# Kernel optimization log

Measured on AMD Instinct MI355X. Metric: run time of the kernel, lower is better.

Reference implementation:

```python
import math
import jax, jax.numpy as jnp
from jax import lax

D_MODEL = 1024
BATCH = 4
SEQ = 8192
DEPTH = 4

GRID_W = 64
CTX_LEN = 256
N_EVEN = (DEPTH + 1) // 2
N_ODD = DEPTH // 2

D_CONV = 256
CONV_WIDTH = 3
RWKV_HEADS = 12
RWKV_HD = 64
D_RWKV = RWKV_HEADS * RWKV_HD
LORA_DECAY = 64
LORA_A = 64
LORA_G = 128
RWKV_COLS = 3 * D_RWKV + 2 * LORA_DECAY + 2 * LORA_A + LORA_G
D_IN_EVEN = 3 * D_CONV + RWKV_COLS
DECAY_SCALE = math.exp(-0.5)
GN_EPS = 64e-5
DIFF_HEADS = 6
DIFF_HD = 64
DIFF_VD = 2 * DIFF_HD
D_DIFF = DIFF_HEADS * DIFF_VD
AXIS_DIM = DIFF_HD // 2
ROPE_BASE = 10000.0
Q_BLOCK = 128
GMLP_GROUPS = 4
D_GMLP = 256
GMLP_GD = D_GMLP // GMLP_GROUPS
GMLP_CHUNK = 128
D_IN_ODD = 3 * D_DIFF + 2 * D_GMLP
N_EXPERTS = 16
EC_FACTOR = 2
D_EXPERT = 2048
ALPHA = (2.0 * DEPTH) ** 0.25
BETA = (8.0 * DEPTH) ** -0.25
LN_EPS = 1e-5
RMS_EPS = 1e-5


def layer_norm(x, g, b, eps=LN_EPS):
    xf = x.astype(jnp.float32)
    mu = jnp.mean(xf, axis=-1, keepdims=True)
    var = jnp.mean(jnp.square(xf - mu), axis=-1, keepdims=True)
    return ((xf - mu) * lax.rsqrt(var + eps)).astype(x.dtype) * g + b


def rms_norm(x, g):
    xf = x.astype(jnp.float32)
    return (xf * lax.rsqrt(jnp.mean(jnp.square(xf), axis=-1, keepdims=True) + RMS_EPS)).astype(x.dtype) * g


def shift_prev(u):
    return jnp.pad(u, ((0, 0), (1, 0), (0, 0)))[:, :-1]


def shift_next(u):
    return jnp.pad(u, ((0, 0), (0, 1), (0, 0)))[:, 1:]


def short_conv_mixer(p, conv_w):
    bg, cg, xin = jnp.split(p, 3, axis=-1)
    u = cg * xin
    return bg * (conv_w[0] * shift_prev(u) + conv_w[1] * u + conv_w[2] * shift_next(u))


def rwkv_features(p, shift_mu, decay_up, decay_0, a_up, a_0, g_up, k_xi, k_alpha):
    B, T, _ = p.shape
    H, K = RWKV_HEADS, RWKV_HD
    p = p + shift_mu * (0.5 * (shift_prev(p) + shift_next(p)) - p)
    r, k, v, dd, da, dg = jnp.split(
        p, [D_RWKV, 2 * D_RWKV, 3 * D_RWKV, 3 * D_RWKV + 2 * LORA_DECAY,
            3 * D_RWKV + 2 * LORA_DECAY + 2 * LORA_A], axis=-1)
    dd = dd.reshape(B, T, 2, LORA_DECAY)
    da = da.reshape(B, T, 2, LORA_A)
    w = jnp.exp(-DECAY_SCALE * jax.nn.sigmoid(decay_0 + jnp.einsum("btdr,drc->btdc", jnp.tanh(dd), decay_up)))
    a = jax.nn.sigmoid(a_0 + jnp.einsum("btdr,drc->btdc", da, a_up))
    g = jax.nn.sigmoid(dg) @ g_up
    kk = (k * k_xi).reshape(B, T, H, K)
    kk = kk * lax.rsqrt(jnp.sum(jnp.square(kk.astype(jnp.float32)), axis=-1, keepdims=True) + 1e-12).astype(kk.dtype)
    w = w.reshape(B, T, 2, H, K)
    a = a.reshape(B, T, 2, H, K)
    k_rep = k.reshape(B, T, 1, H, K) * (1.0 + (a - 1.0) * k_alpha.reshape(H, K))
    return (r.reshape(B, T, H, K), w, kk, a, k_rep, v.reshape(B, T, H, K), g)


def wkv_scan(s0, feats, d, reverse):
    r, w, kk, a, k_rep, v, _ = feats

    def step(s, inp):
        r_t, w_t, kk_t, a_t, k_t, v_t = inp
        sa = jnp.einsum("bhvk,bhk->bhv", s, kk_t)
        s = (s * w_t[:, :, None, :] - sa[..., None] * (kk_t * a_t)[:, :, None, :]
             + v_t[..., None] * k_t[:, :, None, :])
        return s, jnp.einsum("bhvk,bhk->bhv", s, r_t)

    xs = tuple(jnp.swapaxes(z, 0, 1).astype(jnp.float32)
               for z in (r, w[:, :, d], kk, a[:, :, d], k_rep[:, :, d], v))
    s_final, ys = lax.scan(step, s0, xs, reverse=reverse)
    return s_final, jnp.swapaxes(ys, 0, 1)


def rwkv_output(y, feats, r_bonus, gn_g, gn_b):
    r, _, _, _, k_rep, v, g = feats
    B, T = r.shape[:2]
    H, K = RWKV_HEADS, RWKV_HD
    yn = layer_norm(y.astype(r.dtype), gn_g.reshape(H, K), gn_b.reshape(H, K), eps=GN_EPS)
    bonus = jnp.sum(r * jnp.mean(k_rep, axis=2) * r_bonus.reshape(H, K), axis=-1, keepdims=True) * v
    return g * (yn + bonus).reshape(B, T, D_RWKV)


def rwkv_mixer(pc, px, shift_mu, decay_up, decay_0, a_up, a_0, g_up, k_xi, k_alpha,
               r_bonus, gn_g, gn_b, ctx_out):
    fc = rwkv_features(pc, shift_mu, decay_up, decay_0, a_up, a_0, g_up, k_xi, k_alpha)
    fx = rwkv_features(px, shift_mu, decay_up, decay_0, a_up, a_0, g_up, k_xi, k_alpha)
    B = px.shape[0]
    y_c, y_x = [], []
    for d, rev in ((0, False), (1, True)):
        s0 = jnp.zeros((B, RWKV_HEADS, RWKV_HD, RWKV_HD), jnp.float32)
        s_ctx, yc_d = wkv_scan(s0, fc, d, rev)
        _, yx_d = wkv_scan(s_ctx, fx, d, rev)
        y_c.append(yc_d)
        y_x.append(yx_d)
    out_x = rwkv_output(y_x[0] + y_x[1], fx, r_bonus, gn_g, gn_b)
    out_c = rwkv_output(y_c[0] + y_c[1], fc, r_bonus, gn_g, gn_b) if ctx_out else None
    return out_c, out_x


def even_mixer(hc, hx, w_in, w_out, conv_w, shift_mu, decay_up, decay_0, a_up, a_0, g_up,
               k_xi, k_alpha, r_bonus, gn_g, gn_b, ctx_out):
    px = hx @ w_in
    pc = hc @ (w_in if ctx_out else w_in[:, 3 * D_CONV:])
    rw_c_in = pc[..., 3 * D_CONV:] if ctx_out else pc
    rw_c, rw_x = rwkv_mixer(rw_c_in, px[..., 3 * D_CONV:], shift_mu, decay_up, decay_0, a_up, a_0,
                            g_up, k_xi, k_alpha, r_bonus, gn_g, gn_b, ctx_out)
    yx = jnp.concatenate([short_conv_mixer(px[..., :3 * D_CONV], conv_w), rw_x], axis=-1) @ w_out
    yc = None
    if ctx_out:
        yc = jnp.concatenate([short_conv_mixer(pc[..., :3 * D_CONV], conv_w), rw_c], axis=-1) @ w_out
    return yc, yx


def axial_rope_tables(T):
    rows = T // GRID_W
    row = jnp.repeat(jnp.arange(rows), GRID_W).astype(jnp.float32)
    col = jnp.tile(jnp.arange(GRID_W), rows).astype(jnp.float32)
    inv = ROPE_BASE ** (-jnp.arange(0, AXIS_DIM, 2, dtype=jnp.float32) / AXIS_DIM)
    ang_r = row[:, None] * inv
    ang_c = col[:, None] * inv
    return jnp.cos(ang_r), jnp.sin(ang_r), jnp.cos(ang_c), jnp.sin(ang_c)


def rotate(x, cos, sin):
    x1, x2 = jnp.split(x, 2, axis=-1)
    cos = cos[None, :, None, None, :].astype(x.dtype)
    sin = sin[None, :, None, None, :].astype(x.dtype)
    return jnp.concatenate([x1 * cos - x2 * sin, x1 * sin + x2 * cos], axis=-1)


def axial_rope(x, tables):
    cr, sr, cc, sc = tables
    return jnp.concatenate([rotate(x[..., :AXIS_DIM], cr, sr), rotate(x[..., AXIS_DIM:], cc, sc)], axis=-1)


def diff_attn(q, k, v, lam):
    s = jnp.einsum("bhmqd,bhmkd->bhmqk", q, k).astype(jnp.float32) * (DIFF_HD ** -0.5)
    p = jax.nn.softmax(s, axis=-1)
    pd = (p[:, :, 0] - lam * p[:, :, 1]).astype(v.dtype)
    return jnp.einsum("bhqk,bhkv->bhqv", pd, v)


def diff_attention_mixer(qc, kc, vc, qx, kx, vx, lam_q1, lam_k1, lam_q2, lam_k2, subln_g, lam_init):
    B, T, _ = qx.shape
    tables = axial_rope_tables(T)

    def split_qk(z):
        return z.reshape(B, z.shape[1], DIFF_HEADS, 2, DIFF_HD)

    def to_bhm(z):
        return jnp.transpose(z, (0, 2, 3, 1, 4))

    def v_heads(z):
        return jnp.transpose(z.reshape(B, z.shape[1], DIFF_HEADS, DIFF_VD), (0, 2, 1, 3))

    def head_norm(o):
        return (rms_norm(o, subln_g) * (1.0 - lam_init)).reshape(B, o.shape[1], D_DIFF)

    lam = (jnp.exp(jnp.sum(lam_q1 * lam_k1).astype(jnp.float32))
           - jnp.exp(jnp.sum(lam_q2 * lam_k2).astype(jnp.float32)) + lam_init)
    kc_h, vc_h = to_bhm(split_qk(kc)), v_heads(vc)
    qx_h = to_bhm(axial_rope(split_qk(qx), tables))
    k_all = jnp.concatenate([kc_h, to_bhm(axial_rope(split_qk(kx), tables))], axis=3)
    v_all = jnp.concatenate([vc_h, v_heads(vx)], axis=2)
    nb = T // Q_BLOCK
    q_blocks = jnp.moveaxis(qx_h.reshape(B, DIFF_HEADS, 2, nb, Q_BLOCK, DIFF_HD), 3, 0)
    o_blocks = lax.map(lambda qb: diff_attn(qb, k_all, v_all, lam), q_blocks)
    out_x = head_norm(jnp.transpose(o_blocks, (1, 0, 3, 2, 4)).reshape(B, T, DIFF_HEADS, DIFF_VD))
    out_c = None
    if qc is not None:
        o_c = diff_attn(to_bhm(split_qk(qc)), kc_h, vc_h, lam)
        out_c = head_norm(jnp.transpose(o_c, (0, 2, 1, 3)))
    return out_c, out_x


def chunk_gmlp(p, ln_g, ln_b, ws, bs):
    B, T, _ = p.shape
    u, v = jnp.split(jax.nn.gelu(p, approximate=False), 2, axis=-1)
    v = layer_norm(v, ln_g, ln_b).reshape(B, T // GMLP_CHUNK, GMLP_CHUNK, GMLP_GROUPS, GMLP_GD)
    mixed = jnp.einsum("gpq,bnqgc->bnpgc", ws, v) + jnp.transpose(bs)[None, None, :, :, None]
    return u * mixed.reshape(B, T, D_GMLP)


def odd_mixer(hc, hx, w_in, w_out, lam_q1, lam_k1, lam_q2, lam_k2, subln_g,
              gmlp_ln_g, gmlp_ln_b, gmlp_ws, gmlp_bs, lam_init, ctx_out):
    px = hx @ w_in
    qx, kx, vx, gx = jnp.split(px, [D_DIFF, 2 * D_DIFF, 3 * D_DIFF], axis=-1)
    if ctx_out:
        qc, kc, vc, gc = jnp.split(hc @ w_in, [D_DIFF, 2 * D_DIFF, 3 * D_DIFF], axis=-1)
    else:
        kc, vc = jnp.split(hc @ w_in[:, D_DIFF:3 * D_DIFF], 2, axis=-1)
        qc, gc = None, None
    att_c, att_x = diff_attention_mixer(qc, kc, vc, qx, kx, vx, lam_q1, lam_k1, lam_q2, lam_k2,
                                        subln_g, lam_init)
    yx = jnp.concatenate([att_x, chunk_gmlp(gx, gmlp_ln_g, gmlp_ln_b, gmlp_ws, gmlp_bs)], axis=-1) @ w_out
    yc = None
    if ctx_out:
        yc = jnp.concatenate([att_c, chunk_gmlp(gc, gmlp_ln_g, gmlp_ln_b, gmlp_ws, gmlp_bs)], axis=-1) @ w_out
    return yc, yx


def expert_choice_ffn(h, w_router, w_e1, w_e3, w_e2):
    B, T, _ = h.shape
    cap = EC_FACTOR * T // N_EXPERTS
    aff = jax.nn.softmax(jnp.einsum("btd,de->bte", h, w_router).astype(jnp.float32), axis=-1)
    gate, idx = lax.top_k(jnp.swapaxes(aff, 1, 2), cap)
# ... rest of the reference not shown
```

## Files before the change

kernel.hip:

```cpp
#include <hip/hip_runtime.h>
#include <cstdio>
#include <cstdint>
#include <cmath>

#ifndef MK_MULTI
#define MK_MULTI 0
#endif
#ifndef CHUNKED_SCAN
#define CHUNKED_SCAN 1
#endif

#define GAS __attribute__((address_space(1)))
#define LAS __attribute__((address_space(3)))
typedef unsigned short bf16_t;
typedef short bf16x8 __attribute__((ext_vector_type(8)));
typedef float f32x4 __attribute__((ext_vector_type(4)));
typedef float f32x2 __attribute__((ext_vector_type(2)));
typedef float f32x16 __attribute__((ext_vector_type(16)));
typedef unsigned u32x4 __attribute__((ext_vector_type(4)));
typedef unsigned u32x2 __attribute__((ext_vector_type(2)));
typedef __bf16 bf16x2_t __attribute__((ext_vector_type(2)));

constexpr int NB = 4, TT = 8192, DM = 1024, NLAT = NB * TT, CTXL = 256, NCTX = NB * CTXL, MROWS = NLAT + NCTX;
constexpr int DEPTH = 4;
// ... 287 lines not shown
#pragma unroll
                for (int bj = 0; bj < 2; ++bj)
#pragma unroll
                    for (int n = 0; n < 2; ++n) { const f32x4 v = acc[ai][bj][m][n]; u32x2 o; o.x = pk2(v[0], v[1]); o.y = pk2(v[2], v[3]); *(u32x2*)(rowp + bj * HALF + n * 16) = o; } }
    }
};
struct EpiOdd {
    bf16_t* P; bf16_t* Q; bf16_t* KA; const float* rope;
    __device__ __forceinline__ void operator()(const f32x4 (&acc)[2][2][4][2], const Unit& u, int wr, int wc, int fr, int fq) const {
        const int row0 = u.pm * BM + wr * 64 + fr, col0 = u.pn * BM + wc * 32 + 4 * fq;
        if (u.pn >= 6) {
#pragma unroll
            for (int ai = 0; ai < 2; ++ai)
#pragma unroll
                for (int m = 0; m < 4; ++m) { bf16_t* rowp = P + (size_t)(row0 + ai * HALF + m * 16) * P_LD + col0;
#pragma unroll
                    for (int bj = 0; bj < 2; ++bj)
#pragma unroll
                        for (int n = 0; n < 2; ++n) { const f32x4 v = acc[ai][bj][m][n]; u32x2 o; o.x = pk2(v[0], v[1]); o.y = pk2(v[2], v[3]); *(u32x2*)(rowp + bj * HALF + n * 16) = o; } }
            return;
        }
        const bool isk = u.pn >= 3, isctx = u.pm >= NLAT / BM; const int axis = wc & 1;
        const int cq = col0 - (isk ? 768 : 0);
#pragma unroll
        for (int ai = 0; ai < 2; ++ai)
#pragma unroll
            for (int m = 0; m < 4; ++m) { const int row = row0 + ai * HALF + m * 16;
                f32x4 cs = {1.f, 1.f, 1.f, 1.f}, sn = {0.f, 0.f, 0.f, 0.f}; size_t orow;
                if (!isctx) { const int t = row & (TT - 1); const int pos = axis ? 128 + (t & 63) : (t >> 6);
                    cs = *(const f32x4*)(rope + pos * 16 + 4 * fq); sn = *(const f32x4*)(rope + 192 * 16 + pos * 16 + 4 * fq);
                    orow = isk ? (size_t)(row >> 13) * LKEYS + CTXL + t : (size_t)row; }
                else { const int rc = row - NLAT; orow = isk ? (size_t)(rc >> 8) * LKEYS + (rc & 255) : (size_t)row; }
                bf16_t* op = (isk ? KA : Q) + orow * 768 + cq; const float sc = isk ? 1.f : QSCALE;
#pragma unroll
                for (int bj = 0; bj < 2; ++bj) { const f32x4 x1 = acc[ai][bj][m][0], x2 = acc[ai][bj][m][1];
                    const f32x4 o1 = (x1 * cs - x2 * sn) * sc, o2 = (x1 * sn + x2 * cs) * sc;
                    u32x2 a; a.x = pk2(o1[0], o1[1]); a.y = pk2(o1[2], o1[3]); *(u32x2*)(op + bj * HALF) = a;
                    u32x2 b; b.x = pk2(o2[0], o2[1]); b.y = pk2(o2[2], o2[3]); *(u32x2*)(op + bj * HALF + 16) = b; } }
    }
};
struct EpiRes {
    float* X; const float* modl;
    __device__ __forceinline__ void operator()(const f32x4 (&acc)[2][2][4][2], const Unit& u, int wr, int wc, int fr, int fq) const {
        const int row0 = u.pm * BM + wr * 64 + fr, col0 = u.pn * BM + wc * 32 + 4 * fq;
        const int mi = (u.pm * BM < NLAT) ? (u.pm * BM) / TT : 4;
        const float* gate = modl + mi * 6144 + 2 * DM;
        f32x4 gv[2][2];
#pragma unroll
        for (int bj = 0; bj < 2; ++bj)
#pragma unroll
            for (int n = 0; n < 2; ++n) gv[bj][n] = *(const f32x4*)(gate + col0 + bj * HALF + n * 16);
#pragma unroll
        for (int ai = 0; ai < 2; ++ai)
#pragma unroll
            for (int m = 0; m < 4; ++m) { float* rowp = X + (size_t)(row0 + ai * HALF + m * 16) * DM + col0;
#pragma unroll
                for (int bj = 0; bj < 2; ++bj)
#pragma unroll
                    for (int n = 0; n < 2; ++n) { f32x4* p = (f32x4*)(rowp + bj * HALF + n * 16); const f32x4 x = *p; *p = x * ALPHA_DN + gv[bj][n] * acc[ai][bj][m][n]; } }
    }
};
struct EpiSwiGLU {
    bf16_t* HID;
    __device__ __forceinline__ void operator()(const f32x4 (&acc)[2][2][4][2], const Unit& u, int wr, int wc, int fr, int fq) const {
        const int row0 = u.pm * BM + wr * 64 + fr, f0 = u.pn * HALF + wc * 32 + 4 * fq;
#pragma unroll
        for (int ai = 0; ai < 2; ++ai) if (ai == 0 || !u.hf)
#pragma unroll
            for (int m = 0; m < 4; ++m) { bf16_t* rowp = HID + (size_t)(row0 + ai * HALF + m * 16) * D_EXP + f0;
#pragma unroll
                for (int n = 0; n < 2; ++n) { const f32x4 a = acc[ai][0][m][n], b = acc[ai][1][m][n]; float h[4];
#pragma unroll
                    for (int j = 0; j < 4; ++j) h[j] = a[j] / (1.f + __expf(-a[j])) * b[j];
                    u32x2 o; o.x = pk2(h[0], h[1]); o.y = pk2(h[2], h[3]); *(u32x2*)(rowp + n * 16) = o; } }
    }
};
struct EpiYE {
    bf16_t* YE; const float* gate;
    __device__ __forceinline__ void operator()(const f32x4 (&acc)[2][2][4][2], const Unit& u, int wr, int wc, int fr, int fq) const {
        const int row0 = u.pm * BM + wr * 64 + fr, col0 = u.pn * BM + wc * 32 + 4 * fq;
        float gts[2][4];
#pragma unroll
// ... 170 lines not shown
            else if (seg == 3) { if (kk >= 192 && kk < 256) v = aup[(size_t)(1 * 64 + kk - 192) * 768 + col]; }
            else { if (kk >= 256) v = gup[(size_t)(kk - 256) * 768 + col]; }
            WL[(size_t)n * LORA_K + kk] = (bf16_t)f2bf(v);
        }
    }
}

__device__ __forceinline__ void phase_modh(const Ctx& C, const Args& A, int l) {
    const float* X = (const float*)(A.ws + WS_X); bf16_t* H = (bf16_t*)(A.ws + WS_H); const float* MOD = (const float*)(A.ws + WS_MOD) + (size_t)l * 5 * 6144;
    for (int row = C.gw; row < MROWS; row += C.NGW) {
        const float* md = MOD + row_mi(row) * 6144;
#pragma unroll
        for (int j = 0; j < 4; ++j) { const int col = 4 * C.lane + 256 * j; const f32x4 x = *(const f32x4*)(X + (size_t)row * DM + col), sh = *(const f32x4*)(md + col), sc = *(const f32x4*)(md + DM + col);
            const f32x4 h = x * (sc + 1.f) + sh; u32x2 o; o.x = pk2(h[0], h[1]); o.y = pk2(h[2], h[3]); *(u32x2*)(H + (size_t)row * DM + col) = o; }
    }
}

__device__ __forceinline__ f32x4 ld4bf(const bf16_t* p) { const u32x2 u = *(const u32x2*)p; return (f32x4){bflo(u.x), bfhi(u.x), bflo(u.y), bfhi(u.y)}; }
__device__ __forceinline__ void st4bf(bf16_t* p, f32x4 v) { u32x2 o; o.x = pk2(v[0], v[1]); o.y = pk2(v[2], v[3]); *(u32x2*)p = o; }
__device__ __forceinline__ void seq_info(int row, bool& hasp, bool& hasn) {
    if (row < NLAT) { const int t = row & (TT - 1); hasp = t > 0; hasn = t < TT - 1; }
    else { const int t = (row - NLAT) & (CTXL - 1); hasp = t > 0; hasn = t < CTXL - 1; }
}
__device__ __forceinline__ void phase_ef1(const Ctx& C, const Args& A, int l) {
    const int i2 = l >> 1; unsigned char* ws = A.ws;
    const bf16_t* P = (const bf16_t*)(ws + WS_P); bf16_t* A2 = (bf16_t*)(ws + WS_A2); unsigned char* SCN = ws + WS_SCN; bf16_t* LIN = (bf16_t*)(ws + WS_LIN);
    const float* cw = A.in[I_CONVW] + (size_t)i2 * 3 * 256; const float* mu = A.in[I_MU] + (size_t)i2 * RWKV_COLS; const float* kxi = A.in[I_KXI] + (size_t)i2 * 768;
    const f32x4 z4 = {0.f, 0.f, 0.f, 0.f};
    for (int row = C.gw; row < MROWS; row += C.NGW) {
        bool hasp, hasn; seq_info(row, hasp, hasn);
        const bf16_t* p0 = P + (size_t)row * P_LD; const bf16_t* pm = p0 - P_LD; const bf16_t* pp = p0 + P_LD;
        {
            const int j4 = 4 * C.lane;
            const f32x4 bg = ld4bf(p0 + j4), u0 = ld4bf(p0 + 256 + j4) * ld4bf(p0 + 512 + j4);
            const f32x4 um = hasp ? ld4bf(pm + 256 + j4) * ld4bf(pm + 512 + j4) : z4, up = hasn ? ld4bf(pp + 256 + j4) * ld4bf(pp + 512 + j4) : z4;
            const f32x4 w0 = *(const f32x4*)(cw + j4), w1 = *(const f32x4*)(cw + 256 + j4), w2 = *(const f32x4*)(cw + 512 + j4);
            st4bf(A2 + (size_t)row * DM + j4, bg * (w0 * um + w1 * u0 + w2 * up));
        }
#pragma unroll
        for (int it = 0; it < 11; ++it) {
            const int c = it * 256 + 4 * C.lane;
            if (c < RWKV_COLS) {
                const f32x4 x0 = ld4bf(p0 + 768 + c), xm = hasp ? ld4bf(pm + 768 + c) : z4, xp = hasn ? ld4bf(pp + 768 + c) : z4, m4 = *(const f32x4*)(mu + c);
                const f32x4 ps = x0 + m4 * ((xm + xp) * 0.5f - x0);
                if (it < 3) { const int head = c >> 6, kx = c & 63; st4bf_(SCN + (size_t)(row * 12 + head) * SC_REC + SC_R + kx * 2, ps); }
                else if (it < 6) { const int c1 = c - 768, head = c1 >> 6, kx = c1 & 63; const f32x4 kv = ps * *(const f32x4*)(kxi + c1);
                    const float ss = sum16(kv[0] * kv[0] + kv[1] * kv[1] + kv[2] * kv[2] + kv[3] * kv[3]); const float rn = rsqrtf(ss + 1e-12f);
                    unsigned char* base = SCN + (size_t)(row * 12 + head) * SC_REC + kx * 2;
                    st4bf_(base + SC_KK, kv * rn); st4bf_(base + SC_KR, ps); st4bf_(base + SC_KR + 256, ps); }
                else if (it < 9) { const int c1 = c - 1536, head = c1 >> 6, kx = c1 & 63; st4bf_(SCN + (size_t)(row * 12 + head) * SC_REC + SC_V + kx * 2, ps); }
                else { const int c1 = c - 2304; f32x4 o;
                    if (c1 < 128) { o = (f32x4){tanhf(ps[0]), tanhf(ps[1]), tanhf(ps[2]), tanhf(ps[3])}; }
                    else if (c1 < 256) { o = ps; }
                    else { o = (f32x4){sigmoidf_(ps[0]), sigmoidf_(ps[1]), sigmoidf_(ps[2]), sigmoidf_(ps[3])}; }
                    st4bf(LIN + (size_t)row * LORA_K + c1, o); }
            }
        }
    }
}

__device__ __forceinline__ int scan_row(int i, int b, int d) {
    if (d == 0) return i < CTXL ? NLAT + b * CTXL + i : b * TT + (i - CTXL);
    return i < CTXL ? NLAT + b * CTXL + (CTXL - 1 - i) : b * TT + (TT - 1 - (i - CTXL));
}
__device__ __forceinline__ float red8(float v) {
    v += __uint_as_float((unsigned)__builtin_amdgcn_update_dpp(0, (int)__float_as_uint(v), 0xB1, 0xF, 0xF, true));
    v += __uint_as_float((unsigned)__builtin_amdgcn_update_dpp(0, (int)__float_as_uint(v), 0x4E, 0xF, 0xF, true));
    v += __uint_as_float((unsigned)__builtin_amdgcn_update_dpp(0, (int)__float_as_uint(v), 0x141, 0xF, 0xF, true));
    return v;
}
__device__ __forceinline__ float red16(float v) {
    v += __uint_as_float((unsigned)__builtin_amdgcn_update_dpp(0, (int)__float_as_uint(v), 0xB1, 0xF, 0xF, true));
    v += __uint_as_float((unsigned)__builtin_amdgcn_update_dpp(0, (int)__float_as_uint(v), 0x4E, 0xF, 0xF, true));
    v += __uint_as_float((unsigned)__builtin_amdgcn_update_dpp(0, (int)__float_as_uint(v), 0x141, 0xF, 0xF, true));
    v += __uint_as_float((unsigned)__builtin_amdgcn_update_dpp(0, (int)__float_as_uint(v), 0x140, 0xF, 0xF, true));
    return v;
}
__device__ __forceinline__ void phase_scan(const Ctx& C, const Args& A) {
    for (int u = blockIdx.x; u < 192; u += C.G) {
    const int half = u & 1, d = (u >> 1) & 1, h = (u >> 2) % 12, b = u / 48;
// ... 262 lines not shown
            _Pragma("unroll") for (int ks = 0; ks < 4; ++ks) acc = __builtin_amdgcn_mfma_f32_32x32x16_bf16(A4[ks], *(const LAS bf16x8*)(bp + ks * 32), acc, 0, 0, 0); \
            if (isS) { cs_store_t(Sn, acc, ti, tj, r32, hi); }     \
            else {     \
                const int step0 = (ch_) * CS_L; const int sgn = d ? -1 : 1; \
                const int row0 = (step0 < CTXL) ? (NLAT + b * CTXL + (d ? CTXL - 1 - step0 : step0)) : (b * TT + (d ? TT - 1 - (step0 - CTXL) : step0 - CTXL)); \
                float* yp = Y + (size_t)(row0 + sgn * (ti * 32 + 4 * hi)) * 768 + h * 64 + tj * 32 + r32; const long ys = (long)sgn * 768; \
                _Pragma("unroll") for (int reg = 0; reg < 16; ++reg) yp[ys * ((reg & 3) + 8 * (reg >> 2))] = acc[reg]; } \
            CS_BAR(); } while (0)
        CSB_LOAD(afA, cA0, cA1, 0); CSB_LOAD(afB, cB0, cB1, 1);
        static_assert(CS_NCH % 3 == 0, "chunk loop is unrolled by three");
        for (int ch = 0; ch < CS_NCH; ch += 3) {
            if (ch == 0) CSB_LOAD(afC, cC0, cC1, 2);
            CSB_STEP(afA, cA0, cA1, ch);     if (ch + 3 < CS_NCH) CSB_LOAD(afA, cA0, cA1, ch + 3);
            CSB_STEP(afB, cB0, cB1, ch + 1); if (ch + 4 < CS_NCH) CSB_LOAD(afB, cB0, cB1, ch + 4);
            CSB_STEP(afC, cC0, cC1, ch + 2); if (ch + 5 < CS_NCH) CSB_LOAD(afC, cC0, cC1, ch + 5);
        }
        CS_BAR();
    }
#undef CSB_LOAD
#undef CSB_STEP
}

#undef CS_BAR
__device__ __forceinline__ void phase_ef2(const Ctx& C, const Args& A, int l) {
    const int i2 = l >> 1; unsigned char* ws = A.ws;
    const unsigned char* SCN = ws + WS_SCN; const float* Y0 = (const float*)(ws + WS_Y); const float* Y1 = Y0 + (size_t)MROWS * 768;
    const bf16_t* G = (const bf16_t*)(ws + WS_G); bf16_t* A2 = (bf16_t*)(ws + WS_A2);
    const float* rb = A.in[I_RBON] + (size_t)i2 * 768; const float* gg = A.in[I_GNG] + (size_t)i2 * 768; const float* gb = A.in[I_GNB] + (size_t)i2 * 768;
    for (int row = C.gw; row < MROWS; row += C.NGW) {
#pragma unroll
        for (int it = 0; it < 3; ++it) {
            const int c = it * 256 + 4 * C.lane, head = c >> 6, kx = c & 63;
            const f32x4 y = *(const f32x4*)(Y0 + (size_t)row * 768 + c) + *(const f32x4*)(Y1 + (size_t)row * 768 + c);
            const float mean = sum16((y[0] + y[1]) + (y[2] + y[3])) * (1.f / 64.f);
            const f32x4 dd = y - mean;
            const float var = sum16((dd[0] * dd[0] + dd[1] * dd[1]) + (dd[2] * dd[2] + dd[3] * dd[3])) * (1.f / 64.f);
            const float rstd = rsqrtf(var + GN_EPS);
            const unsigned char* base = SCN + (size_t)(row * 12 + head) * SC_REC + kx * 2;
            const f32x4 r = ld4bf_(base + SC_R), v = ld4bf_(base + SC_V), k0 = ld4bf_(base + SC_KR), k1 = ld4bf_(base + SC_KR + 256);
            const f32x4 rb4 = *(const f32x4*)(rb + c);
            const f32x4 t = r * (k0 + k1) * 0.5f * rb4;
            const float bs = sum16((t[0] + t[1]) + (t[2] + t[3]));
            const f32x4 yn = dd * rstd * *(const f32x4*)(gg + c) + *(const f32x4*)(gb + c);
            const f32x4 g = ld4bf(G + (size_t)row * 768 + c);
            st4bf(A2 + (size_t)row * DM + 256 + c, g * (yn + v * bs));
        }
    }
}

__device__ __forceinline__ void phase_of1(const Ctx& C, const Args& A, int l) {
    const int i2 = l >> 1; unsigned char* ws = A.ws;
    const bf16_t* P = (const bf16_t*)(ws + WS_P); bf16_t* A2 = (bf16_t*)(ws + WS_A2); bf16_t* VT = (bf16_t*)(ws + WS_VT);
    const float* lng = A.in[I_GLNG] + (size_t)i2 * 256; const float* lnb = A.in[I_GLNB] + (size_t)i2 * 256;
    const float* gws = A.in[I_GWS] + (size_t)i2 * 4 * 128 * 128; const float* gbs = A.in[I_GBS] + (size_t)i2 * 4 * 128;
    LAS bf16_t* vt = (LAS bf16_t*)C.lds;
    LAS bf16_t* uL = (LAS bf16_t*)C.lds;
    LAS bf16_t* vT = (LAS bf16_t*)(C.lds + 128 * 528);
    const int r32 = C.lane & 31, hi = C.lane >> 5;
    for (int it = blockIdx.x; it < 256 + 8 * 7; it += C.G) {
        const bool isctx = it >= 256; const int uc = isctx ? (it - 256) / 7 : 0, pc = isctx ? (it - 256) % 7 : 0; const int u = it;
        const int b = isctx ? (uc >> 1) : (u >> 6), pos0 = isctx ? (uc & 1) * 128 : (u & 63) * 128;
        const int row0 = isctx ? NLAT + b * CTXL + pos0 : b * TT + pos0, L0 = isctx ? pos0 : CTXL + pos0;
        const int hh0 = isctx ? pc : 0, hh1 = isctx ? (pc < 6 ? pc + 1 : 0) : 6; const bool doC = !isctx || pc == 6;
        for (int hh = hh0; hh < hh1; ++hh) {
#pragma unroll
            for (int i = 0; i < 4; ++i) { const int piece = C.tid + NTHR * i, r = piece >> 4, part = piece & 15;
                *(LAS u32x4*)(vt + r * 136 + part * 8) = *(const u32x4*)(P + (size_t)(row0 + r) * P_LD + 1536 + hh * 128 + part * 8); }
// ... 150 lines not shown
            for (int d = 0; d < 4; ++d)
#pragma unroll
                for (int i = 0; i < 16; ++i) { const float o = O[d][i] * invl - xch[(qw * 64 + d * 16 + i) * 64 + C.lane]; O[d][i] = o; ss += o * o; }
            ss += __shfl_xor(ss, 32);
            const float rn = rsqrtf(ss * (1.f / 128.f) + RMS_EPS) * (1.f - lam_init);
            bf16_t* orow = A2 + (size_t)(qrow0 + qw * 32 + r32) * DM + h * 128;
#pragma unroll
            for (int d = 0; d < 4; ++d)
#pragma unroll
                for (int g4 = 0; g4 < 4; ++g4) { const int dd = 32 * d + 8 * g4 + 4 * hi; const f32x4 sg = *(const f32x4*)(subg + dd);
                    const f32x4 v = {O[d][4 * g4] * rn * sg[0], O[d][4 * g4 + 1] * rn * sg[1], O[d][4 * g4 + 2] * rn * sg[2], O[d][4 * g4 + 3] * rn * sg[3]};
                    st4bf(orow + dd, v); } }
        __syncthreads();
    }
}

__device__ __forceinline__ void phase_rt(const Ctx& C, const Args& A, int l) {
    unsigned char* ws = A.ws; float* X = (float*)(ws + WS_X); bf16_t* H = (bf16_t*)(ws + WS_H); float* AFF = (float*)(ws + WS_AFF);
    const float* MOD = (const float*)(ws + WS_MOD) + (size_t)l * 5 * 6144;
    const float* lng = A.in[I_LNG] + (size_t)(l * 2 + 0) * DM; const float* lnb = A.in[I_LNB] + (size_t)(l * 2 + 0) * DM;
    LAS float* wrs = (LAS float*)C.lds;
    { const float* wr = A.in[I_WR] + (size_t)l * DM * 16; for (int i = C.tid; i < DM * 16; i += NTHR) wrs[(i & 15) * 1024 + (i >> 4)] = wr[i]; }
    __syncthreads();
    f32x4 xn[4];
    if (C.gw < MROWS) {
#pragma unroll
        for (int j = 0; j < 4; ++j) xn[j] = *(const f32x4*)(X + (size_t)C.gw * DM + 4 * C.lane + 256 * j); }
    for (int row = C.gw; row < MROWS; row += C.NGW) {
        const float* md = MOD + row_mi(row) * 6144;
        f32x4 x[4]; float s = 0.f;
#pragma unroll
        for (int j = 0; j < 4; ++j) { x[j] = xn[j]; s += (x[j][0] + x[j][1]) + (x[j][2] + x[j][3]); }
        if (row + C.NGW < MROWS) {
#pragma unroll
            for (int j = 0; j < 4; ++j) xn[j] = *(const f32x4*)(X + (size_t)(row + C.NGW) * DM + 4 * C.lane + 256 * j); }
        const float mean = wave_sum(s) * (1.f / DM); float s2 = 0.f;
#pragma unroll
        for (int j = 0; j < 4; ++j) { x[j] = x[j] - mean; s2 += (x[j][0] * x[j][0] + x[j][1] * x[j][1]) + (x[j][2] * x[j][2] + x[j][3] * x[j][3]); }
        const float rstd = rsqrtf(wave_sum(s2) * (1.f / DM) + LN_EPS);
        float v[16];
#pragma unroll
        for (int e = 0; e < 16; ++e) v[e] = 0.f;
#pragma unroll
        for (int j = 0; j < 4; ++j) { const int col = 4 * C.lane + 256 * j;
            const f32x4 x1 = x[j] * rstd * *(const f32x4*)(lng + col) + *(const f32x4*)(lnb + col);
            *(f32x4*)(X + (size_t)row * DM + col) = x1;
            const f32x4 h = x1 * (*(const f32x4*)(md + 4 * DM + col) + 1.f) + *(const f32x4*)(md + 3 * DM + col);
            st4bf(H + (size_t)row * DM + col, h);
#pragma unroll
            for (int e = 0; e < 16; ++e) { const f32x4 w = *(const LAS f32x4*)(wrs + e * 1024 + col); v[e] += (h[0] * w[0] + h[1] * w[1]) + (h[2] * w[2] + h[3] * w[3]); }
            __builtin_amdgcn_sched_barrier(0); }
#pragma unroll
        for (int i = 0; i < 8; ++i) { const float send = (C.lane & 32) ? v[i] : v[i + 8], keep = (C.lane & 32) ? v[i + 8] : v[i]; v[i] = keep + __shfl_xor(send, 32); }
#pragma unroll
        for (int i = 0; i < 4; ++i) { const float send = (C.lane & 16) ? v[i] : v[i + 4], keep = (C.lane & 16) ? v[i + 4] : v[i]; v[i] = keep + __shfl_xor(send, 16); }
#pragma unroll
        for (int i = 0; i < 2; ++i) { const float send = (C.lane & 8) ? v[i] : v[i + 2], keep = (C.lane & 8) ? v[i + 2] : v[i]; v[i] = keep + __shfl_xor(send, 8); }
        { const float send = (C.lane & 4) ? v[0] : v[1], keep = (C.lane & 4) ? v[1] : v[0]; v[0] = keep + __shfl_xor(send, 4); }
        float z = v[0]; z += __shfl_xor(z, 1); z += __shfl_xor(z, 2);
        float mx = z;
#pragma unroll
        for (int o = 4; o < 64; o <<= 1) mx = fmaxf(mx, __shfl_xor(mx, o));
        const float ex = expf(z - mx); float sm = ex;
#pragma unroll
        for (int o = 4; o < 64; o <<= 1) sm += __shfl_xor(sm, o);
        if ((C.lane & 3) == 0) AFF[(size_t)row * 16 + (C.lane >> 2)] = ex / sm;
    }
}

__device__ __forceinline__ void phase_tk(const Ctx& C, const Args& A) {
// ... 37 lines not shown
#pragma unroll
        for (int o = 1; o < 64; o <<= 1) { const unsigned t = __shfl_up(inc, o); if (C.lane >= o) inc += t; }
        if (C.lane == 63) wtot[C.wave] = inc;
        __syncthreads();
        unsigned wbase = 0u;
        for (int w = 0; w < C.wave; ++w) wbase += wtot[w];
        const unsigned excl = wbase + inc - pk;
        unsigned rg = excl & 0xffffu, re = excl >> 16;
        const int ngt = cap - need;
        for (int j = 0; j < per; ++j) { const int i = i0 + j; if (i < n) { const unsigned k = key[i]; int pos = -1;
            if (k > prefix) { pos = (int)rg; ++rg; } else if (k == prefix) { if ((int)re < need) pos = ngt + (int)re; ++re; }
            const int row = row0 + i;
            if (pos >= 0) { IDX[slot0 + pos] = row; GATE[slot0 + pos] = __uint_as_float(k); SLOT[(size_t)row * 16 + e] = slot0 + pos; }
            else SLOT[(size_t)row * 16 + e] = -1; } }
        if (isctx && b == 0 && C.tid < ESLOTS - 4224) { IDX[e * ESLOTS + 4224 + C.tid] = 0; GATE[e * ESLOTS + 4224 + C.tid] = 0.f; }
        __syncthreads();
    }
}

__device__ __forceinline__ void phase_cb(const Ctx& C, const Args& A, int l) {
    unsigned char* ws = A.ws; float* X = (float*)(ws + WS_X); bf16_t* H = (bf16_t*)(ws + WS_H); const int* SLOT = (const int*)(ws + WS_SLOT); const bf16_t* YE = (const bf16_t*)(ws + WS_YE);
    const float* MOD = (const float*)(ws + WS_MOD) + (size_t)l * 5 * 6144; const float* MODN = MOD + 5 * 6144;
    const float* lng = A.in[I_LNG] + (size_t)(l * 2 + 1) * DM; const float* lnb = A.in[I_LNB] + (size_t)(l * 2 + 1) * DM;
    int svn = -1; f32x4 xn[4];
    if (C.gw < MROWS) { svn = SLOT[(size_t)C.gw * 16 + (C.lane & 15)];
#pragma unroll
        for (int j = 0; j < 4; ++j) xn[j] = *(const f32x4*)(X + (size_t)C.gw * DM + 4 * C.lane + 256 * j); }
    for (int row = C.gw; row < MROWS; row += C.NGW) {
        const int mi = row_mi(row); const float* md = MOD + mi * 6144;
        const int sv = svn;
        unsigned mask = (unsigned)__ballot(sv >= 0) & 0xffffu;
        f32x4 acc[4];
#pragma unroll
        for (int j = 0; j < 4; ++j) acc[j] = (f32x4){0.f, 0.f, 0.f, 0.f};
        u32x2 y0[4], y1[4]; bool h0 = false, h1 = false;
        if (mask) { const int e = __builtin_ctz(mask); mask &= mask - 1; h0 = true; const int sl = __builtin_amdgcn_readlane(sv, e);
#pragma unroll
            for (int j = 0; j < 4; ++j) y0[j] = *(const u32x2*)(YE + (size_t)sl * DM + 4 * C.lane + 256 * j); }
        if (mask) { const int e = __builtin_ctz(mask); mask &= mask - 1; h1 = true; const int sl = __builtin_amdgcn_readlane(sv, e);
#pragma unroll
            for (int j = 0; j < 4; ++j) y1[j] = *(const u32x2*)(YE + (size_t)sl * DM + 4 * C.lane + 256 * j); }
        f32x4 x[4];
#pragma unroll
        for (int j = 0; j < 4; ++j) x[j] = xn[j];
        if (row + C.NGW < MROWS) { svn = SLOT[(size_t)(row + C.NGW) * 16 + (C.lane & 15)];
#pragma unroll
            for (int j = 0; j < 4; ++j) xn[j] = *(const f32x4*)(X + (size_t)(row + C.NGW) * DM + 4 * C.lane + 256 * j); }
        if (h0) {
#pragma unroll
            for (int j = 0; j < 4; ++j) acc[j] += (f32x4){__uint_as_float(y0[j].x << 16), __uint_as_float(y0[j].x & 0xffff0000u), __uint_as_float(y0[j].y << 16), __uint_as_float(y0[j].y & 0xffff0000u)}; }
        if (h1) {
#pragma unroll
            for (int j = 0; j < 4; ++j) acc[j] += (f32x4){__uint_as_float(y1[j].x << 16), __uint_as_float(y1[j].x & 0xffff0000u), __uint_as_float(y1[j].y << 16), __uint_as_float(y1[j].y & 0xffff0000u)}; }
        while (mask) { const int e = __builtin_ctz(mask); mask &= mask - 1; const int sl = __builtin_amdgcn_readlane(sv, e);
#pragma unroll
            for (int j = 0; j < 4; ++j) acc[j] += ld4bf(YE + (size_t)sl * DM + 4 * C.lane + 256 * j); }
        float sm = 0.f;
#pragma unroll
        for (int j = 0; j < 4; ++j) { const int col = 4 * C.lane + 256 * j; x[j] = x[j] * ALPHA_DN + *(const f32x4*)(md + 5 * DM + col) * acc[j];
            sm += (x[j][0] + x[j][1]) + (x[j][2] + x[j][3]); }
        const float mean = wave_sum(sm) * (1.f / DM); float s2 = 0.f;
#pragma unroll
        for (int j = 0; j < 4; ++j) { x[j] = x[j] - mean; s2 += (x[j][0] * x[j][0] + x[j][1] * x[j][1]) + (x[j][2] * x[j][2] + x[j][3] * x[j][3]); }
        const float rstd = rsqrtf(wave_sum(s2) * (1.f / DM) + LN_EPS);
#pragma unroll
        for (int j = 0; j < 4; ++j) { const int col = 4 * C.lane + 256 * j;
            const f32x4 x2 = x[j] * rstd * *(const f32x4*)(lng + col) + *(const f32x4*)(lnb + col);
            *(f32x4*)(X + (size_t)row * DM + col) = x2;
            if (l < DEPTH - 1) { const float* mn = MODN + mi * 6144; st4bf(H + (size_t)row * DM + col, x2 * (*(const f32x4*)(mn + DM + col) + 1.f) + *(const f32x4*)(mn + col)); }
            else if (row < NLAT) *(f32x4*)(A.out + (size_t)row * DM + col) = x2; }
    }
}


#ifndef GEMM_NOINLINE
#define GEMM_NOINLINE 0
#endif
#if GEMM_NOINLINE
#define GEMM_FN __device__ __noinline__
#else
#define GEMM_FN __device__ __forceinline__
#endif
GEMM_FN void gphase_in(LAS unsigned char* lds, unsigned char* ws, int nN, int G) {
    int bx = blockIdx.x; asm volatile("" : "+s"(bx), "+s"(G));
    pg8::Gemm g{(const bf16_t*)(ws + WS_H), (const bf16_t*)(ws + WS_WIN), DM}; pg8::Order<0> S; S.init(MROWS / 256, nN, G, bx, nullptr, 0);
    pg8::EpiBf16 E{(bf16_t*)(ws + WS_P), P_LD}; pg8::gemm_phase(lds, g, S, E); }
GEMM_FN void gphase_in_odd(LAS unsigned char* lds, unsigned char* ws, int G) {
    int bx = blockIdx.x; asm volatile("" : "+s"(bx), "+s"(G));
    pg8::Gemm g{(const bf16_t*)(ws + WS_H), (const bf16_t*)(ws + WS_WIN), DM}; pg8::Order<0> S; S.init(MROWS / 256, D_IN_ODD / 256, G, bx, nullptr, 0);
    pg8::EpiOdd E{(bf16_t*)(ws + WS_P), (bf16_t*)(ws + WS_Q), (bf16_t*)(ws + WS_KA), (const float*)(ws + WS_ROPE)}; pg8::gemm_phase(lds, g, S, E); }
GEMM_FN void gphase_lora(LAS unsigned char* lds, unsigned char* ws, const float* d0, const float* a0, const float* kal, int G) {
    int bx = blockIdx.x; asm volatile("" : "+s"(bx), "+s"(G));
// ... 129 lines not shown
```

Measured before the change: 12.59 ms.

## Pipeline row loads and hoist per-column parameters in elementwise epilogue phases

Several row-wise phases (ef1, ef2, router/LN, expert-combine) now keep loop-invariant per-column parameters such as LN gain and bias, mu, kxi, modulation scale and shift in registers instead of reloading them every row. ef1 switches to contiguous row ranges per wave with a rolling window of neighbour rows, so each row is loaded once rather than three times. ef2 software-prefetches the next row, and the rope and residual epilogues issue all loads before doing the stores. The aim is to cut redundant global loads and hide memory latency, at the cost of higher register pressure and a different row-to-wave assignment.

```diff
diff --git a/kernel.hip b/kernel.hip
--- a/kernel.hip
+++ b/kernel.hip
@@ -333,14 +333,19 @@
         }
         const bool isk = u.pn >= 3, isctx = u.pm >= NLAT / BM; const int axis = wc & 1;
         const int cq = col0 - (isk ? 768 : 0);
+        f32x4 csr[2][4], snr[2][4];
 #pragma unroll
         for (int ai = 0; ai < 2; ++ai)
 #pragma unroll
+            for (int m = 0; m < 4; ++m) { const int row = row0 + ai * HALF + m * 16; csr[ai][m] = (f32x4){1.f, 1.f, 1.f, 1.f}; snr[ai][m] = (f32x4){0.f, 0.f, 0.f, 0.f};
+                if (!isctx) { const int t = row & (TT - 1); const int pos = axis ? 128 + (t & 63) : (t >> 6);
+                    csr[ai][m] = *(const f32x4*)(rope + pos * 16 + 4 * fq); snr[ai][m] = *(const f32x4*)(rope + 192 * 16 + pos * 16 + 4 * fq); } }
+#pragma unroll
+        for (int ai = 0; ai < 2; ++ai)
+#pragma unroll
             for (int m = 0; m < 4; ++m) { const int row = row0 + ai * HALF + m * 16;
-                f32x4 cs = {1.f, 1.f, 1.f, 1.f}, sn = {0.f, 0.f, 0.f, 0.f}; size_t orow;
-                if (!isctx) { const int t = row & (TT - 1); const int pos = axis ? 128 + (t & 63) : (t >> 6);
-                    cs = *(const f32x4*)(rope + pos * 16 + 4 * fq); sn = *(const f32x4*)(rope + 192 * 16 + pos * 16 + 4 * fq);
-                    orow = isk ? (size_t)(row >> 13) * LKEYS + CTXL + t : (size_t)row; }
+                const f32x4 cs = csr[ai][m], sn = snr[ai][m]; size_t orow;
+                if (!isctx) { const int t = row & (TT - 1); orow = isk ? (size_t)(row >> 13) * LKEYS + CTXL + t : (size_t)row; }
                 else { const int rc = row - NLAT; orow = isk ? (size_t)(rc >> 8) * LKEYS + (rc & 255) : (size_t)row; }
                 bf16_t* op = (isk ? KA : Q) + orow * 768 + cq; const float sc = isk ? 1.f : QSCALE;
 #pragma unroll
@@ -362,13 +367,19 @@
 #pragma unroll
             for (int n = 0; n < 2; ++n) gv[bj][n] = *(const f32x4*)(gate + col0 + bj * HALF + n * 16);
 #pragma unroll
-        for (int ai = 0; ai < 2; ++ai)
+        for (int ai = 0; ai < 2; ++ai) { f32x4 xr[4][2][2];
+#pragma unroll
+            for (int m = 0; m < 4; ++m) { const float* rowp = X + (size_t)(row0 + ai * HALF + m * 16) * DM + col0;
+#pragma unroll
+                for (int bj = 0; bj < 2; ++bj)
+#pragma unroll
+                    for (int n = 0; n < 2; ++n) xr[m][bj][n] = *(const f32x4*)(rowp + bj * HALF + n * 16); }
 #pragma unroll
             for (int m = 0; m < 4; ++m) { float* rowp = X + (size_t)(row0 + ai * HALF + m * 16) * DM + col0;
 #pragma unroll
                 for (int bj = 0; bj < 2; ++bj)
 #pragma unroll
-                    for (int n = 0; n < 2; ++n) { f32x4* p = (f32x4*)(rowp + bj * HALF + n * 16); const f32x4 x = *p; *p = x * ALPHA_DN + gv[bj][n] * acc[ai][bj][m][n]; } }
+                    for (int n = 0; n < 2; ++n) *(f32x4*)(rowp + bj * HALF + n * 16) = xr[m][bj][n] * ALPHA_DN + gv[bj][n] * acc[ai][bj][m][n]; } }
     }
 };
 struct EpiSwiGLU {
@@ -585,29 +596,45 @@
     if (row < NLAT) { const int t = row & (TT - 1); hasp = t > 0; hasn = t < TT - 1; }
     else { const int t = (row - NLAT) & (CTXL - 1); hasp = t > 0; hasn = t < CTXL - 1; }
 }
+struct Ef1Row { u32x2 bg, ua, ub, m[11]; };
+__device__ __forceinline__ f32x4 bf4(u32x2 u) { return (f32x4){bflo(u.x), bfhi(u.x), bflo(u.y), bfhi(u.y)}; }
+__device__ __forceinline__ void ef1_load(Ef1Row& R, const bf16_t* P, int row, int lane) {
+    row = row < 0 ? 0 : row > MROWS - 1 ? MROWS - 1 : row;
+    const bf16_t* p = P + (size_t)row * P_LD + 4 * lane;
+    R.bg = *(const u32x2*)p; R.ua = *(const u32x2*)(p + 256); R.ub = *(const u32x2*)(p + 512);
+#pragma unroll
+    for (int it = 0; it < 11; ++it) R.m[it] = *(const u32x2*)(p + 768 + it * 256);
+}
 __device__ __forceinline__ void phase_ef1(const Ctx& C, const Args& A, int l) {
     const int i2 = l >> 1; unsigned char* ws = A.ws;
     const bf16_t* P = (const bf16_t*)(ws + WS_P); bf16_t* A2 = (bf16_t*)(ws + WS_A2); unsigned char* SCN = ws + WS_SCN; bf16_t* LIN = (bf16_t*)(ws + WS_LIN);
     const float* cw = A.in[I_CONVW] + (size_t)i2 * 3 * 256; const float* mu = A.in[I_MU] + (size_t)i2 * RWKV_COLS; const float* kxi = A.in[I_KXI] + (size_t)i2 * 768;
-    const f32x4 z4 = {0.f, 0.f, 0.f, 0.f};
-    for (int row = C.gw; row < MROWS; row += C.NGW) {
+    const int j4 = 4 * C.lane;
+    const f32x4 w0 = *(const f32x4*)(cw + j4), w1 = *(const f32x4*)(cw + 256 + j4), w2 = *(const f32x4*)(cw + 512 + j4);
+    f32x4 mur[11], kxr[3];
+#pragma unroll
+    for (int it = 0; it < 11; ++it) mur[it] = (it * 256 + j4 < RWKV_COLS) ? *(const f32x4*)(mu + it * 256 + j4) : (f32x4){0.f, 0.f, 0.f, 0.f};
+#pragma unroll
+    for (int it = 0; it < 3; ++it) kxr[it] = *(const f32x4*)(kxi + it * 256 + j4);
+    const int row0 = (int)(((long)C.gw * MROWS) / C.NGW), row1 = (int)(((long)(C.gw + 1) * MROWS) / C.NGW);
+    Ef1Row Ra, Rb, Rc, Rd;
+    ef1_load(Ra, P, row0 - 1, C.lane); ef1_load(Rb, P, row0, C.lane); ef1_load(Rc, P, row0 + 1, C.lane);
+    for (int row = row0; row < row1; ++row) {
+        ef1_load(Rd, P, row + 2, C.lane);
         bool hasp, hasn; seq_info(row, hasp, hasn);
-        const bf16_t* p0 = P + (size_t)row * P_LD; const bf16_t* pm = p0 - P_LD; const bf16_t* pp = p0 + P_LD;
+        const float fp = hasp ? 1.f : 0.f, fn = hasn ? 1.f : 0.f;
         {
-            const int j4 = 4 * C.lane;
-            const f32x4 bg = ld4bf(p0 + j4), u0 = ld4bf(p0 + 256 + j4) * ld4bf(p0 + 512 + j4);
-            const f32x4 um = hasp ? ld4bf(pm + 256 + j4) * ld4bf(pm + 512 + j4) : z4, up = hasn ? ld4bf(pp + 256 + j4) * ld4bf(pp + 512 + j4) : z4;
-            const f32x4 w0 = *(const f32x4*)(cw + j4), w1 = *(const f32x4*)(cw + 256 + j4), w2 = *(const f32x4*)(cw + 512 + j4);
+            const f32x4 bg = bf4(Rb.bg), u0 = bf4(Rb.ua) * bf4(Rb.ub), um = bf4(Ra.ua) * bf4(Ra.ub) * fp, up = bf4(Rc.ua) * bf4(Rc.ub) * fn;
             st4bf(A2 + (size_t)row * DM + j4, bg * (w0 * um + w1 * u0 + w2 * up));
         }
 #pragma unroll
         for (int it = 0; it < 11; ++it) {
-            const int c = it * 256 + 4 * C.lane;
+            const int c = it * 256 + j4;
             if (c < RWKV_COLS) {
-                const f32x4 x0 = ld4bf(p0 + 768 + c), xm = hasp ? ld4bf(pm + 768 + c) : z4, xp = hasn ? ld4bf(pp + 768 + c) : z4, m4 = *(const f32x4*)(mu + c);
+                const f32x4 x0 = bf4(Rb.m[it]), xm = bf4(Ra.m[it]) * fp, xp = bf4(Rc.m[it]) * fn, m4 = mur[it];
                 const f32x4 ps = x0 + m4 * ((xm + xp) * 0.5f - x0);
                 if (it < 3) { const int head = c >> 6, kx = c & 63; st4bf_(SCN + (size_t)(row * 12 + head) * SC_REC + SC_R + kx * 2, ps); }
-                else if (it < 6) { const int c1 = c - 768, head = c1 >> 6, kx = c1 & 63; const f32x4 kv = ps * *(const f32x4*)(kxi + c1);
+                else if (it < 6) { const int c1 = c - 768, head = c1 >> 6, kx = c1 & 63; const f32x4 kv = ps * kxr[it < 6 ? (it >= 3 ? it - 3 : 0) : 0];
                     const float ss = sum16(kv[0] * kv[0] + kv[1] * kv[1] + kv[2] * kv[2] + kv[3] * kv[3]); const float rn = rsqrtf(ss + 1e-12f);
                     unsigned char* base = SCN + (size_t)(row * 12 + head) * SC_REC + kx * 2;
                     st4bf_(base + SC_KK, kv * rn); st4bf_(base + SC_KR, ps); st4bf_(base + SC_KR + 256, ps); }
@@ -619,6 +646,7 @@
                     st4bf(LIN + (size_t)row * LORA_K + c1, o); }
             }
         }
+        Ra = Rb; Rb = Rc; Rc = Rd;
     }
 }
 
@@ -927,27 +955,41 @@
 }
 
 #undef CS_BAR
+struct Ef2Row { f32x4 y0[3], y1[3]; u32x2 r[3], v[3], k0[3], k1[3], g[3]; };
+__device__ __forceinline__ void ef2_load(Ef2Row& R, const float* Y0, const float* Y1, const unsigned char* SCN, const bf16_t* G, int row, int lane) {
+#pragma unroll
+    for (int it = 0; it < 3; ++it) { const int c = it * 256 + 4 * lane, head = c >> 6, kx = c & 63;
+        R.y0[it] = *(const f32x4*)(Y0 + (size_t)row * 768 + c); R.y1[it] = *(const f32x4*)(Y1 + (size_t)row * 768 + c);
+        const unsigned char* base = SCN + (size_t)(row * 12 + head) * SC_REC + kx * 2;
+        R.r[it] = *(const u32x2*)(base + SC_R); R.v[it] = *(const u32x2*)(base + SC_V); R.k0[it] = *(const u32x2*)(base + SC_KR); R.k1[it] = *(const u32x2*)(base + SC_KR + 256);
+        R.g[it] = *(const u32x2*)(G + (size_t)row * 768 + c); }
+}
 __device__ __forceinline__ void phase_ef2(const Ctx& C, const Args& A, int l) {
     const int i2 = l >> 1; unsigned char* ws = A.ws;
     const unsigned char* SCN = ws + WS_SCN; const float* Y0 = (const float*)(ws + WS_Y); const float* Y1 = Y0 + (size_t)MROWS * 768;
     const bf16_t* G = (const bf16_t*)(ws + WS_G); bf16_t* A2 = (bf16_t*)(ws + WS_A2);
     const float* rb = A.in[I_RBON] + (size_t)i2 * 768; const float* gg = A.in[I_GNG] + (size_t)i2 * 768; const float* gb = A.in[I_GNB] + (size_t)i2 * 768;
+    f32x4 rbr[3], ggr[3], gbr[3];
+#pragma unroll
+    for (int it = 0; it < 3; ++it) { const int c = it * 256 + 4 * C.lane; rbr[it] = *(const f32x4*)(rb + c); ggr[it] = *(const f32x4*)(gg + c); gbr[it] = *(const f32x4*)(gb + c); }
+    Ef2Row Rn;
+    if (C.gw < MROWS) ef2_load(Rn, Y0, Y1, SCN, G, C.gw, C.lane);
     for (int row = C.gw; row < MROWS; row += C.NGW) {
+        const Ef2Row R = Rn;
+        { const int nr = row + C.NGW < MROWS ? row + C.NGW : row; ef2_load(Rn, Y0, Y1, SCN, G, nr, C.lane); }
 #pragma unroll
         for (int it = 0; it < 3; ++it) {
-            const int c = it * 256 + 4 * C.lane, head = c >> 6, kx = c & 63;
-            const f32x4 y = *(const f32x4*)(Y0 + (size_t)row * 768 + c) + *(const f32x4*)(Y1 + (size_t)row * 768 + c);
+            const int c = it * 256 + 4 * C.lane;
+            const f32x4 y = R.y0[it] + R.y1[it];
             const float mean = sum16((y[0] + y[1]) + (y[2] + y[3])) * (1.f / 64.f);
             const f32x4 dd = y - mean;
             const float var = sum16((dd[0] * dd[0] + dd[1] * dd[1]) + (dd[2] * dd[2] + dd[3] * dd[3])) * (1.f / 64.f);
             const float rstd = rsqrtf(var + GN_EPS);
-            const unsigned char* base = SCN + (size_t)(row * 12 + head) * SC_REC + kx * 2;
-            const f32x4 r = ld4bf_(base + SC_R), v = ld4bf_(base + SC_V), k0 = ld4bf_(base + SC_KR), k1 = ld4bf_(base + SC_KR + 256);
-            const f32x4 rb4 = *(const f32x4*)(rb + c);
-            const f32x4 t = r * (k0 + k1) * 0.5f * rb4;
+            const f32x4 r = bf4(R.r[it]), v = bf4(R.v[it]), k0 = bf4(R.k0[it]), k1 = bf4(R.k1[it]);
+            const f32x4 t = r * (k0 + k1) * 0.5f * rbr[it];
             const float bs = sum16((t[0] + t[1]) + (t[2] + t[3]));
-            const f32x4 yn = dd * rstd * *(const f32x4*)(gg + c) + *(const f32x4*)(gb + c);
-            const f32x4 g = ld4bf(G + (size_t)row * 768 + c);
+            const f32x4 yn = dd * rstd * ggr[it] + gbr[it];
+            const f32x4 g = bf4(R.g[it]);
             st4bf(A2 + (size_t)row * DM + 256 + c, g * (yn + v * bs));
         }
     }
@@ -1144,18 +1186,25 @@
     LAS float* wrs = (LAS float*)C.lds;
     { const float* wr = A.in[I_WR] + (size_t)l * DM * 16; for (int i = C.tid; i < DM * 16; i += NTHR) wrs[(i & 15) * 1024 + (i >> 4)] = wr[i]; }
     __syncthreads();
+    const int row0 = (int)(((long)C.gw * MROWS) / C.NGW), row1 = (int)(((long)(C.gw + 1) * MROWS) / C.NGW);
+    f32x4 lngr[4], lnbr[4], scr[4], shr[4]; int cmi = -1;
+#pragma unroll
+    for (int j = 0; j < 4; ++j) { const int col = 4 * C.lane + 256 * j; lngr[j] = *(const f32x4*)(lng + col); lnbr[j] = *(const f32x4*)(lnb + col); scr[j] = lngr[j]; shr[j] = lngr[j]; }
     f32x4 xn[4];
-    if (C.gw < MROWS) {
-#pragma unroll
-        for (int j = 0; j < 4; ++j) xn[j] = *(const f32x4*)(X + (size_t)C.gw * DM + 4 * C.lane + 256 * j); }
-    for (int row = C.gw; row < MROWS; row += C.NGW) {
-        const float* md = MOD + row_mi(row) * 6144;
+    if (row0 < row1) {
+#pragma unroll
+        for (int j = 0; j < 4; ++j) xn[j] = *(const f32x4*)(X + (size_t)row0 * DM + 4 * C.lane + 256 * j); }
+    for (int row = row0; row < row1; ++row) {
+        const int mi = row_mi(row);
+        if (mi != cmi) { cmi = mi; const float* md = MOD + mi * 6144;
+#pragma unroll
+            for (int j = 0; j < 4; ++j) { const int col = 4 * C.lane + 256 * j; scr[j] = *(const f32x4*)(md + 4 * DM + col) + 1.f; shr[j] = *(const f32x4*)(md + 3 * DM + col); } }
         f32x4 x[4]; float s = 0.f;
 #pragma unroll
         for (int j = 0; j < 4; ++j) { x[j] = xn[j]; s += (x[j][0] + x[j][1]) + (x[j][2] + x[j][3]); }
-        if (row + C.NGW < MROWS) {
-#pragma unroll
-            for (int j = 0; j < 4; ++j) xn[j] = *(const f32x4*)(X + (size_t)(row + C.NGW) * DM + 4 * C.lane + 256 * j); }
+        if (row + 1 < row1) {
+#pragma unroll
+            for (int j = 0; j < 4; ++j) xn[j] = *(const f32x4*)(X + (size_t)(row + 1) * DM + 4 * C.lane + 256 * j); }
         const float mean = wave_sum(s) * (1.f / DM); float s2 = 0.f;
 #pragma unroll
         for (int j = 0; j < 4; ++j) { x[j] = x[j] - mean; s2 += (x[j][0] * x[j][0] + x[j][1] * x[j][1]) + (x[j][2] * x[j][2] + x[j][3] * x[j][3]); }
@@ -1165,9 +1214,9 @@
         for (int e = 0; e < 16; ++e) v[e] = 0.f;
 #pragma unroll
         for (int j = 0; j < 4; ++j) { const int col = 4 * C.lane + 256 * j;
-            const f32x4 x1 = x[j] * rstd * *(const f32x4*)(lng + col) + *(const f32x4*)(lnb + col);
+            const f32x4 x1 = x[j] * rstd * lngr[j] + lnbr[j];
             *(f32x4*)(X + (size_t)row * DM + col) = x1;
-            const f32x4 h = x1 * (*(const f32x4*)(md + 4 * DM + col) + 1.f) + *(const f32x4*)(md + 3 * DM + col);
+            const f32x4 h = x1 * scr[j] + shr[j];
             st4bf(H + (size_t)row * DM + col, h);
 #pragma unroll
             for (int e = 0; e < 16; ++e) { const f32x4 w = *(const LAS f32x4*)(wrs + e * 1024 + col); v[e] += (h[0] * w[0] + h[1] * w[1]) + (h[2] * w[2] + h[3] * w[3]); }
@@ -1251,12 +1300,20 @@
     unsigned char* ws = A.ws; float* X = (float*)(ws + WS_X); bf16_t* H = (bf16_t*)(ws + WS_H); const int* SLOT = (const int*)(ws + WS_SLOT); const bf16_t* YE = (const bf16_t*)(ws + WS_YE);
     const float* MOD = (const float*)(ws + WS_MOD) + (size_t)l * 5 * 6144; const float* MODN = MOD + 5 * 6144;
     const float* lng = A.in[I_LNG] + (size_t)(l * 2 + 1) * DM; const float* lnb = A.in[I_LNB] + (size_t)(l * 2 + 1) * DM;
+    const int row0 = (int)(((long)C.gw * MROWS) / C.NGW), row1 = (int)(((long)(C.gw + 1) * MROWS) / C.NGW);
+    f32x4 lngr[4], lnbr[4], gfr[4], nsc[4], nsh[4]; int cmi = -1;
+#pragma unroll
+    for (int j = 0; j < 4; ++j) { const int col = 4 * C.lane + 256 * j; lngr[j] = *(const f32x4*)(lng + col); lnbr[j] = *(const f32x4*)(lnb + col); gfr[j] = lngr[j]; nsc[j] = lngr[j]; nsh[j] = lngr[j]; }
     int svn = -1; f32x4 xn[4];
-    if (C.gw < MROWS) { svn = SLOT[(size_t)C.gw * 16 + (C.lane & 15)];
-#pragma unroll
-        for (int j = 0; j < 4; ++j) xn[j] = *(const f32x4*)(X + (size_t)C.gw * DM + 4 * C.lane + 256 * j); }
-    for (int row = C.gw; row < MROWS; row += C.NGW) {
-        const int mi = row_mi(row); const float* md = MOD + mi * 6144;
+    if (row0 < row1) { svn = SLOT[(size_t)row0 * 16 + (C.lane & 15)];
+#pragma unroll
+        for (int j = 0; j < 4; ++j) xn[j] = *(const f32x4*)(X + (size_t)row0 * DM + 4 * C.lane + 256 * j); }
+    for (int row = row0; row < row1; ++row) {
+        const int mi = row_mi(row);
+        if (mi != cmi) { cmi = mi; const float* md = MOD + mi * 6144; const float* mn = MODN + mi * 6144;
+#pragma unroll
+            for (int j = 0; j < 4; ++j) { const int col = 4 * C.lane + 256 * j; gfr[j] = *(const f32x4*)(md + 5 * DM + col);
+                if (l < DEPTH - 1) { nsc[j] = *(const f32x4*)(mn + DM + col) + 1.f; nsh[j] = *(const f32x4*)(mn + col); } } }
         const int sv = svn;
         unsigned mask = (unsigned)__ballot(sv >= 0) & 0xffffu;
         f32x4 acc[4];
@@ -1272,9 +1329,9 @@
         f32x4 x[4];
 #pragma unroll
         for (int j = 0; j < 4; ++j) x[j] = xn[j];
-        if (row + C.NGW < MROWS) { svn = SLOT[(size_t)(row + C.NGW) * 16 + (C.lane & 15)];
-#pragma unroll
-            for (int j = 0; j < 4; ++j) xn[j] = *(const f32x4*)(X + (size_t)(row + C.NGW) * DM + 4 * C.lane + 256 * j); }
+        if (row + 1 < row1) { svn = SLOT[(size_t)(row + 1) * 16 + (C.lane & 15)];
+#pragma unroll
+            for (int j = 0; j < 4; ++j) xn[j] = *(const f32x4*)(X + (size_t)(row + 1) * DM + 4 * C.lane + 256 * j); }
         if (h0) {
 #pragma unroll
             for (int j = 0; j < 4; ++j) acc[j] += (f32x4){__uint_as_float(y0[j].x << 16), __uint_as_float(y0[j].x & 0xffff0000u), __uint_as_float(y0[j].y << 16), __uint_as_float(y0[j].y & 0xffff0000u)}; }
@@ -1286,7 +1343,7 @@
             for (int j = 0; j < 4; ++j) acc[j] += ld4bf(YE + (size_t)sl * DM + 4 * C.lane + 256 * j); }
         float sm = 0.f;
 #pragma unroll
-        for (int j = 0; j < 4; ++j) { const int col = 4 * C.lane + 256 * j; x[j] = x[j] * ALPHA_DN + *(const f32x4*)(md + 5 * DM + col) * acc[j];
+        for (int j = 0; j < 4; ++j) { x[j] = x[j] * ALPHA_DN + gfr[j] * acc[j];
             sm += (x[j][0] + x[j][1]) + (x[j][2] + x[j][3]); }
         const float mean = wave_sum(sm) * (1.f / DM); float s2 = 0.f;
 #pragma unroll
@@ -1294,9 +1351,9 @@
         const float rstd = rsqrtf(wave_sum(s2) * (1.f / DM) + LN_EPS);
 #pragma unroll
         for (int j = 0; j < 4; ++j) { const int col = 4 * C.lane + 256 * j;
-            const f32x4 x2 = x[j] * rstd * *(const f32x4*)(lng + col) + *(const f32x4*)(lnb + col);
+            const f32x4 x2 = x[j] * rstd * lngr[j] + lnbr[j];
             *(f32x4*)(X + (size_t)row * DM + col) = x2;
-            if (l < DEPTH - 1) { const float* mn = MODN + mi * 6144; st4bf(H + (size_t)row * DM + col, x2 * (*(const f32x4*)(mn + DM + col) + 1.f) + *(const f32x4*)(mn + col)); }
+            if (l < DEPTH - 1) { st4bf(H + (size_t)row * DM + col, x2 * nsc[j] + nsh[j]); }
             else if (row < NLAT) *(f32x4*)(A.out + (size_t)row * DM + col) = x2; }
     }
 }
```

Measured after the change: 11.85 ms. 1.06x faster.
